# Optimization experiments

Hardware: AMD Instinct MI355X
Metric: run time of the kernel (lower is better)

Reference implementation:

```python
"""One layer of a hybrid autoregressive decoder trunk.

Token-mixing sub-layer: an HGRN2 gated linear recurrence branch (state expansion,
learned per-layer forget-gate lower bound, output gate) and a multi-head latent
attention branch (DeepSeek-V3 style: low-rank q and kv compression, decoupled
rotary key) run in parallel on the same normalised, adaLN-modulated input. Both
branches come from ONE combined input projection. Each branch is projected to
D_MODEL, the branches are merged with per-channel sigmoid gates computed from the
input, and one output projection follows. Channel-mixing sub-layer: dense SwiGLU.
Every sub-layer uses sandwich RMSNorm (pre and post) and adaLN shift/scale/gate
from a per-sequence conditioning vector c.

Inputs:  x (BATCH, SEQ, D_MODEL) float32, c (BATCH, D_MODEL) float32,
         positions (BATCH, SEQ) int32, plus learned parameters.
Output:  (BATCH, SEQ, D_MODEL).
"""
import jax, jax.numpy as jnp
from jax import lax
import numpy as np

D_MODEL = 2048
BATCH = 1
SEQ = 8192
DEPTH = 1

HG_HEADS = 16
HG_KDIM = 128
HG_VDIM = D_MODEL // HG_HEADS
HG_FDIM = HG_HEADS * HG_KDIM
HG_VWIDTH = HG_HEADS * HG_VDIM
HG_CHUNK = 64
MLA_HEADS = 16
Q_LORA = 512
KV_LORA = 512
QK_NOPE = 128
QK_ROPE = 64
V_DIM = 128
QK_DIM = QK_NOPE + QK_ROPE
ROPE_THETA = 10000.0
ATTN_BLOCK = 128
FF_MULT = 256
D_FF = ((8 * D_MODEL + 3 * FF_MULT - 1) // (3 * FF_MULT)) * FF_MULT
N_MOD = 6
EPS = 1e-6
IN_SIZES = (HG_FDIM, HG_FDIM, HG_VWIDTH, HG_VWIDTH,
            Q_LORA, KV_LORA, QK_ROPE,
            D_MODEL, D_MODEL)
IN_WIDTH = sum(IN_SIZES)


def rmsnorm(x, w):
    xf = x.astype(jnp.float32)
    y = xf * lax.rsqrt(jnp.mean(xf * xf, axis=-1, keepdims=True) + EPS)
    return (y * w.astype(jnp.float32)).astype(x.dtype)


def rope_tables(positions):
    inv_freq = ROPE_THETA ** (-jnp.arange(0, QK_ROPE, 2, dtype=jnp.float32) / QK_ROPE)
    ang = positions.astype(jnp.float32)[..., None] * inv_freq
    return jnp.cos(ang), jnp.sin(ang)


def apply_rope(t, cos, sin):
    cos = cos.astype(t.dtype)
    sin = sin.astype(t.dtype)
    t1, t2 = jnp.split(t, 2, axis=-1)
    return jnp.concatenate([t1 * cos - t2 * sin, t2 * cos + t1 * sin], axis=-1)


def hgrn2_chunked(q, k, v, g):
    """Chunkwise gated linear recurrence.
    S_t = diag(exp(g_t)) S_{t-1} + k_t^T v_t ;  o_t = S_t^T q_t.
    q, k, g: (B, S, H, K); v: (B, S, H, V); float32. Returns (B, S, H, V)."""
    B, S, H, K = q.shape
    V = v.shape[-1]
    C = HG_CHUNK
    nc = S // C

    def to_chunks(t):
        return t.reshape(B, nc, C, H, t.shape[-1]).transpose(1, 0, 3, 2, 4)

    tri = jnp.tril(jnp.ones((C, C), dtype=bool))[:, :, None]

    def step(state, inp):
        qc, kc, vc, gc = inp
        b = jnp.cumsum(gc, axis=2)
        o_inter = jnp.einsum('bhck,bhkv->bhcv', qc * jnp.exp(b), state)
        diff = b[:, :, :, None, :] - b[:, :, None, :, :]
        decay = jnp.exp(jnp.where(tri, diff, -jnp.inf))
        scores = jnp.einsum('bhtsk,bhsk->bhts', qc[:, :, :, None, :] * decay, kc)
        o_intra = jnp.einsum('bhts,bhsv->bhtv', scores, vc)
        b_last = b[:, :, -1:, :]
        state = (jnp.exp(b_last[:, :, 0, :])[..., None] * state
                 + jnp.einsum('bhck,bhcv->bhkv', kc * jnp.exp(b_last - b), vc))
        return state, o_inter + o_intra

    s0 = jnp.zeros((B, H, K, V), jnp.float32)
    _, o = lax.scan(step, s0, (to_chunks(q), to_chunks(k), to_chunks(v), to_chunks(g)))
    return o.transpose(1, 0, 3, 2, 4).reshape(B, S, H, V)


def causal_block_attention(q, k, v):
    """Dense causal softmax attention swept in ATTN_BLOCK-query blocks.
    q, k: (B, S, H, QK_DIM); v: (B, S, H, V_DIM). Returns (B, S, H, V_DIM)."""
    B, S, H, Dq = q.shape
    nb = S // ATTN_BLOCK
    qb = q.reshape(B, nb, ATTN_BLOCK, H, Dq).transpose(1, 0, 2, 3, 4)
    k_pos = jnp.arange(S)
    scale = QK_DIM ** -0.5

    def one_block(args):
        q_blk, blk = args
        s = jnp.einsum('bqhd,bkhd->bhqk', q_blk, k,
                       preferred_element_type=jnp.float32) * scale
        q_pos = blk * ATTN_BLOCK + jnp.arange(ATTN_BLOCK)
        s = jnp.where(k_pos[None, :] <= q_pos[:, None], s, -jnp.inf)
        p = jax.nn.softmax(s, axis=-1).astype(v.dtype)
        return jnp.einsum('bhqk,bkhd->bqhd', p, v)

    out = lax.map(one_block, (qb, jnp.arange(nb)))
    return out.transpose(1, 0, 2, 3, 4).reshape(B, S, H, v.shape[-1])


def token_mixer(h, cos, sin, lb, w_in, g_hg_out, w_o_hg, g_q_lora, w_uq,
                g_kv_lora, w_ukv, w_o_mla, w_out):
    B, S, _ = h.shape
    dt = h.dtype
    f32 = jnp.float32
    split_idx = tuple(int(i) for i in np.cumsum(IN_SIZES)[:-1])
    hq, hf, hi, hg, cq, ckv, kr, gate_a, gate_b = jnp.split(h @ w_in, split_idx, axis=-1)

    q = jax.nn.silu(hq.astype(f32)).reshape(B, S, HG_HEADS, HG_KDIM)
    f = lb + (1.0 - lb) * jax.nn.sigmoid(hf.astype(f32))
    log_f = jnp.log(f).reshape(B, S, HG_HEADS, HG_KDIM)
    k = (1.0 - f).reshape(B, S, HG_HEADS, HG_KDIM)
    v = hi.astype(f32).reshape(B, S, HG_HEADS, HG_VDIM)
    o = hgrn2_chunked(q, k, v, log_f)
    o = rmsnorm(o, g_hg_out) * jax.nn.silu(hg.astype(f32)).reshape(B, S, HG_HEADS, HG_VDIM)
    y_a = o.reshape(B, S, HG_VWIDTH).astype(dt) @ w_o_hg

    q_m = (rmsnorm(cq, g_q_lora) @ w_uq).reshape(B, S, MLA_HEADS, QK_DIM)
    q_nope, q_rope = jnp.split(q_m, [QK_NOPE], axis=-1)
    kv = (rmsnorm(ckv, g_kv_lora) @ w_ukv).reshape(B, S, MLA_HEADS, QK_NOPE + V_DIM)
    k_nope, v_m = jnp.split(kv, [QK_NOPE], axis=-1)
    q_rope = apply_rope(q_rope, cos[:, :, None, :], sin[:, :, None, :])
    k_rope = apply_rope(kr, cos, sin)
    q_full = jnp.concatenate([q_nope, q_rope], axis=-1)
    k_full = jnp.concatenate(
        [k_nope, jnp.broadcast_to(k_rope[:, :, None, :], (B, S, MLA_HEADS, QK_ROPE))], axis=-1)
    att = causal_block_attention(q_full, k_full, v_m)
    y_b = att.reshape(B, S, MLA_HEADS * V_DIM) @ w_o_mla

    merged = jax.nn.sigmoid(gate_a) * y_a + jax.nn.sigmoid(gate_b) * y_b
    return merged @ w_out


def swiglu(h, w_gate_up, w_down):
    gate, up = jnp.split(h @ w_gate_up, 2, axis=-1)
    return (jax.nn.silu(gate) * up) @ w_down


def setup_inputs(seed: int = 0) -> dict:
    key = jax.random.key(seed)
    ks = jax.random.split(key, 24)
    f32 = jnp.float32

    def nrm(k, shape, scale):
        return jax.random.normal(k, shape, f32) * scale

    def gain(k, shape):
        return 1.0 + 0.02 * jax.random.normal(k, shape, f32)

    L = DEPTH
    x = jax.random.normal(ks[0], (BATCH, SEQ, D_MODEL), f32)
    c = jax.random.normal(ks[1], (BATCH, D_MODEL), f32)
    offset = jax.random.randint(ks[2], (BATCH, 1), 0, 4096, dtype=jnp.int32)
    positions = (jnp.arange(SEQ, dtype=jnp.int32)[None, :] + offset).astype(jnp.int32)
    return {
        "x": x,
        "c": c,
        "positions": positions,
        "w_ada": nrm(ks[3], (L, D_MODEL, N_MOD * D_MODEL), 0.5 * D_MODEL ** -0.5),
        "b_ada": nrm(ks[4], (L, N_MOD * D_MODEL), 0.01),
        "g_pre_mix": gain(ks[5], (L, D_MODEL)),
        "w_in": nrm(ks[6], (L, D_MODEL, IN_WIDTH), D_MODEL ** -0.5),
        "lb_logits": nrm(ks[7], (DEPTH + 1, HG_FDIM), 0.1),
        "g_hg_out": gain(ks[8], (L, HG_VDIM)),
        "w_o_hg": nrm(ks[9], (L, HG_VWIDTH, D_MODEL), HG_VWIDTH ** -0.5),
        "g_q_lora": gain(ks[10], (L, Q_LORA)),
        "w_uq": nrm(ks[11], (L, Q_LORA, MLA_HEADS * QK_DIM), Q_LORA ** -0.5),
        "g_kv_lora": gain(ks[12], (L, KV_LORA)),
        "w_ukv": nrm(ks[13], (L, KV_LORA, MLA_HEADS * (QK_NOPE + V_DIM)), KV_LORA ** -0.5),
        "w_o_mla": nrm(ks[14], (L, MLA_HEADS * V_DIM, D_MODEL), (MLA_HEADS * V_DIM) ** -0.5),
        "w_out": nrm(ks[15], (L, D_MODEL, D_MODEL), D_MODEL ** -0.5),
        "g_post_mix": gain(ks[16], (L, D_MODEL)),
        "g_pre_ffn": gain(ks[17], (L, D_MODEL)),
        "w_gate_up": nrm(ks[18], (L, D_MODEL, 2 * D_FF), D_MODEL ** -0.5),
        "w_down": nrm(ks[19], (L, D_FF, D_MODEL), D_FF ** -0.5),
        "g_post_ffn": gain(ks[20], (L, D_MODEL)),
    }


def reference(x, c, positions, w_ada, b_ada, g_pre_mix, w_in, lb_logits, g_hg_out,
              w_o_hg, g_q_lora, w_uq, g_kv_lora, w_ukv, w_o_mla, w_out, g_post_mix,
              g_pre_ffn, w_gate_up, w_down, g_post_ffn):
    lb_all = jnp.cumsum(jax.nn.softmax(lb_logits.astype(jnp.float32), axis=0), axis=0)
    cos, sin = rope_tables(positions)
    for l in range(DEPTH):
        mod = jax.nn.silu(c) @ w_ada[l] + b_ada[l]
        sh_m, sc_m, ga_m, sh_f, sc_f, ga_f = jnp.split(mod[:, None, :], N_MOD, axis=-1)
        h = rmsnorm(x, g_pre_mix[l]) * (1.0 + sc_m) + sh_m
        y = token_mixer(h, cos, sin, lb_all[l], w_in[l], g_hg_out[l], w_o_hg[l],
                        g_q_lora[l], w_uq[l], g_kv_lora[l], w_ukv[l], w_o_mla[l], w_out[l])
        x = x + ga_m * rmsnorm(y, g_post_mix[l])
        h = rmsnorm(x, g_pre_ffn[l]) * (1.0 + sc_f) + sh_f
        y = swiglu(h, w_gate_up[l], w_down[l])
        x = x + ga_f * rmsnorm(y, g_post_ffn[l])
    return x
```

## Files before the change

### kernel.hip

```cpp
#include <hip/hip_runtime.h>
#include <hip/hip_bf16.h>
#include <hip/hip_fp16.h>
#include <cstdio>
#include <cstdint>

typedef unsigned short bf16_t;
typedef unsigned short f16_t;

constexpr int S = 8192, D = 2048, H = 16, HK = 128, HV = 128;
constexpr int QL = 512, KVL = 512, NOPE = 128, ROPE = 64, VD = 128, QKD = 192;
constexpr int DFF = 5632, NMOD = 6;
constexpr int IN_W = 13376, IN_WP = 13568;
constexpr int UQ_W = 3072, UKV_W = 4096, GU_W = 11264;
constexpr float EPS = 1e-6f;
constexpr float QSCALE = 0.07216878364870322f * 1.4426950408889634f;

constexpr size_t MiB = 1u << 20;
constexpr size_t WS_CTL = 0;
constexpr size_t WS_MOD = 1 * MiB;
constexpr size_t WS_LB = 1 * MiB + 64 * 1024;
constexpr size_t WS_DG = 1 * MiB + 128 * 1024;
constexpr size_t WS_ROPE = 2 * MiB;
constexpr size_t WS_SSQ = 4 * MiB;
constexpr size_t WS_SSKV = 5 * MiB;
// ... 489 lines not shown
    for (int r = 0; r < 16; ++r) { const int orow = crow(r, hi);
#pragma unroll
        for (int d0 = 0; d0 < 4; ++d0) { const float v = o[d0][r] * rli[r]; const float vn = __shfl_xor(v, 1);
            if ((r32 & 1) == 0) *(unsigned*)(Ow + (size_t)orow * LDQ + d0 * 32 + r32) = cvtpk(v, vn); } }
    WAIT_BAR();
#undef RESC
#undef KBASE
#undef MASKT
#undef STEP
}
#undef DMA16
#undef DMA_K
#undef DMA_V
#undef DMA_R
#undef WAIT_BAR
__device__ __forceinline__ BlockRef make_ref(int h, int qb, bf16_t* qn, const bf16_t* qr, const bf16_t* kn, const bf16_t* vm) {
    BlockRef r; r.Qn = qn + (size_t)qb * QB * LDQ + h * 128; r.Qr = qr + (size_t)qb * QB * LDR + h * 64; r.K = kn + h * 128; r.V = vm + h * 128; r.O = qn + (size_t)qb * QB * LDQ + h * 128; r.P0 = qb * QB; return r;
}
__device__ __forceinline__ void phase(char* lds, LAS3 unsigned char* lds3, bf16_t* qn, const bf16_t* qr, const bf16_t* kn, const bf16_t* kr, const bf16_t* vm, int vcu, int G) {
    constexpr int NITEMS = H * 16;
    for (int L = vcu; L < NITEMS; L += G) {
        const int h = L >> 4, x = L & 15;
        block(make_ref(h, x, qn, qr, kn, vm), kr, lds, lds3);
        block(make_ref(h, 31 - x, qn, qr, kn, vm), kr, lds, lds3);
    }
}
#undef KSWZ
#undef LAS3
#undef SBAR
}
namespace hg {
typedef short bf16x8 __attribute__((ext_vector_type(8)));
typedef short s16x4 __attribute__((ext_vector_type(4)));
typedef float f32x16 __attribute__((ext_vector_type(16)));
typedef float f32x4 __attribute__((ext_vector_type(4)));
typedef unsigned u32x4 __attribute__((ext_vector_type(4)));
typedef unsigned u32x2 __attribute__((ext_vector_type(2)));
typedef _Float16 f16x8 __attribute__((ext_vector_type(8)));
#define LAS3 __attribute__((address_space(3)))
#define KSWZ(row, colB) ((row) * 256 + ((colB) ^ (((row) & 7) << 4)))
#define SBAR() __builtin_amdgcn_sched_barrier(0)
constexpr int O_QES = 0, O_KES = 16384, O_KET = 32768, O_V = 49152, O_ST = 65536, O_BL = 98304, O_SEG = 131072, O_DL = 133120, O_END = 133632;
constexpr int LD = 2048;
__device__ __forceinline__ int crow(int r, int hi) { return (r & 3) + 8 * (r >> 2) + 4 * hi; }
__device__ __forceinline__ unsigned cvtpk(float lo, float hi) { unsigned r; asm volatile("v_cvt_pk_bf16_f32 %0, %1, %2" : "=v"(r) : "v"(lo), "v"(hi)); return r; }
__device__ __forceinline__ int v_rd_base(int lane) { return ((lane & 3) << 3) | (((lane >> 2) & 3) << 6) | (((lane >> 4) & 1) << 5) | (((lane >> 5) & 1) << 8); }

struct Ptrs { const bf16_t* qh; const f16_t* g16; const bf16_t* v; bf16_t* og; const float* ghg; float* U; float* Dg; };

template <bool OUT>
__device__ __forceinline__ void unit(char* lds, LAS3 unsigned char* lds3, const Ptrs& P, int h, int grp) {
    const int tid = threadIdx.x, wid = __builtin_amdgcn_readfirstlane(tid >> 6), lane = tid & 63, r32 = lane & 31, hi = lane >> 5;
    const int tb = wid & 1, vq = wid >> 1;
    const size_t colh = (size_t)h * 128;
    const int vkk = wid * 8 + ((lane & 31) >> 2), vk = (vkk & ~0xC) | ((vkk & 4) << 1) | ((vkk & 8) >> 1);
    const int voff0 = vk * LD + (lane >> 5) * 32 + (lane & 3) * 8;
    const int vb = (int)(uintptr_t)lds + O_V + v_rd_base(lane) + vq * 512;
    f32x16 Sf[2];
    float gsum[16];
#pragma unroll
    for (int j = 0; j < 16; ++j) gsum[j] = 0.f;
    if (OUT) {
        const float* Sin = P.U + ((size_t)(grp * 16 + h) * 128) * 128;
#pragma unroll
        for (int i = 0; i < 2; ++i)
#pragma unroll
            for (int r = 0; r < 16; ++r) Sf[i][r] = Sin[(size_t)(32 * (2 * tb + i) + crow(r, hi)) * 128 + 32 * vq + r32];
    } else { Sf[0] = f32x16{}; Sf[1] = f32x16{}; }
#define WRITE_ST() do { _Pragma("unroll") for (int i = 0; i < 2; ++i) _Pragma("unroll") for (int g = 0; g < 4; ++g) { const int row = 32 * vq + r32, ch = 4 * (2 * tb + i) + g; \
        u32x2 w; w.x = cvtpk(Sf[i][4 * g], Sf[i][4 * g + 1]); w.y = cvtpk(Sf[i][4 * g + 2], Sf[i][4 * g + 3]); \
        *(u32x2*)(lds + O_ST + row * 256 + ((ch * 16) ^ ((row & 7) << 4)) + 8 * hi) = w; } } while (0)
    if (OUT) WRITE_ST();
    for (int c = 0; c < 8; ++c) {
        const size_t tok0 = (size_t)grp * 512 + c * 64;
        { const bf16_t* s_ = P.v + tok0 * LD + colh;
          __builtin_amdgcn_global_load_lds((const unsigned*)(s_ + voff0), (LAS3 unsigned*)(lds3 + O_V + wid * 2048), 16, 0, 0);
          __builtin_amdgcn_global_load_lds((const unsigned*)(s_ + voff0 + 64), (LAS3 unsigned*)(lds3 + O_V + wid * 2048 + 1024), 16, 0, 0); }
        { const int k = tid & 127, qd = tid >> 7; const f16_t* gp = P.g16 + (tok0 + 16 * qd) * LD + colh + k; float cs = 0.f; float* bl = (float*)(lds + O_BL) + (16 * qd) * 128 + k;
          float gv[16];
#pragma unroll
          for (int i = 0; i < 16; ++i) gv[i] = h2f(gp[(size_t)i * LD]);
#pragma unroll
          for (int i = 0; i < 16; ++i) { cs += gv[i]; bl[i * 128] = cs; }
          ((float*)(lds + O_SEG))[qd * 128 + k] = cs; }
        __syncthreads();
        { const int t = tid >> 3, kc = (tid & 7) * 16, qd = t >> 4; float b[16];
          const float* bl = (const float*)(lds + O_BL) + t * 128 + kc; const float* sg = (const float*)(lds + O_SEG) + kc;
#pragma unroll
          for (int j4 = 0; j4 < 4; ++j4) { f32x4 x = *(const f32x4*)(bl + 4 * j4);
              if (qd > 0) x += *(const f32x4*)(sg + 4 * j4); if (qd > 1) x += *(const f32x4*)(sg + 128 + 4 * j4); if (qd > 2) x += *(const f32x4*)(sg + 256 + 4 * j4);
              b[4 * j4] = x[0]; b[4 * j4 + 1] = x[1]; b[4 * j4 + 2] = x[2]; b[4 * j4 + 3] = x[3]; }
          const f16x8 g0 = *(const f16x8*)(P.g16 + (tok0 + t) * LD + colh + kc), g1 = *(const f16x8*)(P.g16 + (tok0 + t) * LD + colh + kc + 8);
          float ke[16], qe[16];
#pragma unroll
          for (int j = 0; j < 16; ++j) { const float gl = (float)(j < 8 ? g0[j] : g1[j - 8]); ke[j] = (1.f - __expf(gl)) * __expf(-b[j]); }
          if (OUT) { const bf16x8 q0 = *(const bf16x8*)(P.qh + (tok0 + t) * LD + colh + kc), q1 = *(const bf16x8*)(P.qh + (tok0 + t) * LD + colh + kc + 8);
#pragma unroll
              for (int j = 0; j < 16; ++j) qe[j] = bf2f((bf16_t)(j < 8 ? q0[j] : q1[j - 8])) * __expf(b[j]);
              u32x4 w0 = {cvtpk(qe[0], qe[1]), cvtpk(qe[2], qe[3]), cvtpk(qe[4], qe[5]), cvtpk(qe[6], qe[7])}, w1 = {cvtpk(qe[8], qe[9]), cvtpk(qe[10], qe[11]), cvtpk(qe[12], qe[13]), cvtpk(qe[14], qe[15])};
              *(u32x4*)(lds + O_QES + KSWZ(t, kc * 2)) = w0; *(u32x4*)(lds + O_QES + KSWZ(t, kc * 2 + 16)) = w1;
              u32x4 k0 = {cvtpk(ke[0], ke[1]), cvtpk(ke[2], ke[3]), cvtpk(ke[4], ke[5]), cvtpk(ke[6], ke[7])}, k1 = {cvtpk(ke[8], ke[9]), cvtpk(ke[10], ke[11]), cvtpk(ke[12], ke[13]), cvtpk(ke[14], ke[15])};
              *(u32x4*)(lds + O_KES + KSWZ(t, kc * 2)) = k0; *(u32x4*)(lds + O_KES + KSWZ(t, kc * 2 + 16)) = k1; }
          { char* kt = lds + O_KET + (t >> 4) * 4096 + kc * 32 + ((t >> 3) & 1) * 16 + (t & 7) * 2;
#pragma unroll
            for (int j = 0; j < 16; ++j) *(unsigned short*)(kt + j * 32) = f2bf(ke[j]); }
          if (t == 63) {
#pragma unroll
              for (int j = 0; j < 16; ++j) { ((float*)(lds + O_DL))[kc + j] = __expf(b[j]); gsum[j] += b[j]; } } }
        asm volatile("s_waitcnt vmcnt(0)" ::: "memory");
        __syncthreads();
        bf16x8 vf[4];
        { s16x4 lo[4], hh[4];
#pragma unroll
          for (int ks = 0; ks < 4; ++ks) { asm volatile("ds_read_b64_tr_b16 %0, %1 offset:%2" : "=&v"(lo[ks]) : "v"(vb), "i"(ks * 4096) : "memory"); asm volatile("ds_read_b64_tr_b16 %0, %1 offset:%2" : "=&v"(hh[ks]) : "v"(vb), "i"(ks * 4096 + 2048) : "memory"); }
          asm volatile("s_waitcnt lgkmcnt(0)" ::: "memory"); SBAR();
#pragma unroll
          for (int ks = 0; ks < 4; ++ks) vf[ks] = (bf16x8){lo[ks][0], lo[ks][1], lo[ks][2], lo[ks][3], hh[ks][0], hh[ks][1], hh[ks][2], hh[ks][3]}; }
        f32x16 o = f32x16{};
        if (OUT) {
            bf16x8 qr[8];
#pragma unroll
            for (int ks = 0; ks < 8; ++ks) qr[ks] = *(const bf16x8*)(lds + O_QES + KSWZ(32 * tb + r32, (ks * 16 + hi * 8) * 2));
            f32x16 p0 = f32x16{}, p1 = f32x16{};
#pragma unroll
            for (int ks = 0; ks < 8; ++ks) p0 = __builtin_amdgcn_mfma_f32_32x32x16_bf16(*(const bf16x8*)(lds + O_KES + KSWZ(r32, (ks * 16 + hi * 8) * 2)), qr[ks], p0, 0, 0, 0);
// ... 11 lines not shown
        auto r0 = __builtin_amdgcn_permlane32_swap(a0, b0, false, false); auto r1 = __builtin_amdgcn_permlane32_swap(a1, b1, false, false); \
        u32x4 w = {r0[0], r1[0], r0[1], r1[1]}; OUTF = *reinterpret_cast<bf16x8*>(&w); } while (0)
            PK4(p0, 0, pa0); PK4(p0, 8, pa1); PK4(p1, 0, pa2); PK4(p1, 8, pa3);
#undef PK4
            o = __builtin_amdgcn_mfma_f32_32x32x16_bf16(pa0, vf[0], o, 0, 0, 0); o = __builtin_amdgcn_mfma_f32_32x32x16_bf16(pa1, vf[1], o, 0, 0, 0);
            o = __builtin_amdgcn_mfma_f32_32x32x16_bf16(pa2, vf[2], o, 0, 0, 0); o = __builtin_amdgcn_mfma_f32_32x32x16_bf16(pa3, vf[3], o, 0, 0, 0);
#pragma unroll
            for (int ks = 0; ks < 8; ++ks) o = __builtin_amdgcn_mfma_f32_32x32x16_bf16(qr[ks], *(const bf16x8*)(lds + O_ST + KSWZ(32 * vq + r32, (ks * 16 + hi * 8) * 2)), o, 0, 0, 0);
        }
#pragma unroll
        for (int i = 0; i < 2; ++i) { const int kb = 2 * tb + i; f32x16 acc = f32x16{};
#pragma unroll
            for (int ks = 0; ks < 4; ++ks) acc = __builtin_amdgcn_mfma_f32_32x32x16_bf16(*(const bf16x8*)(lds + O_KET + ks * 4096 + (32 * kb + r32) * 32 + hi * 16), vf[ks], acc, 0, 0, 0);
#pragma unroll
            for (int r = 0; r < 16; ++r) Sf[i][r] = ((const float*)(lds + O_DL))[32 * kb + crow(r, hi)] * (Sf[i][r] + acc[r]); }
        __syncthreads();
        if (OUT) {
            WRITE_ST();
            { float* ot = (float*)(lds + O_BL);
#pragma unroll
              for (int r = 0; r < 16; ++r) ot[(32 * tb + crow(r, hi)) * 128 + 32 * vq + r32] = o[r]; }
            __syncthreads();
            { const int t = tid >> 3, vc = (tid & 7) * 16; const float* ot = (const float*)(lds + O_BL) + t * 128 + vc; float x[16]; float ss = 0.f;
#pragma unroll
              for (int j4 = 0; j4 < 4; ++j4) { const f32x4 y = *(const f32x4*)(ot + 4 * j4); x[4 * j4] = y[0]; x[4 * j4 + 1] = y[1]; x[4 * j4 + 2] = y[2]; x[4 * j4 + 3] = y[3]; ss += (y[0] * y[0] + y[1] * y[1]) + (y[2] * y[2] + y[3] * y[3]); }
              ss += __shfl_xor(ss, 1); ss += __shfl_xor(ss, 2); ss += __shfl_xor(ss, 4);
              const float rstd = rsqrtf(ss * (1.f / 128.f) + EPS);
              bf16_t* op = P.og + (tok0 + t) * LD + colh + vc; const bf16x8 e0 = *(const bf16x8*)op, e1 = *(const bf16x8*)(op + 8);
#pragma unroll
              for (int j = 0; j < 16; ++j) x[j] = x[j] * rstd * P.ghg[vc + j] * bf2f((bf16_t)(j < 8 ? e0[j] : e1[j - 8]));
              u32x4 w0 = {cvtpk(x[0], x[1]), cvtpk(x[2], x[3]), cvtpk(x[4], x[5]), cvtpk(x[6], x[7])}, w1 = {cvtpk(x[8], x[9]), cvtpk(x[10], x[11]), cvtpk(x[12], x[13]), cvtpk(x[14], x[15])};
              *(u32x4*)op = w0; *(u32x4*)(op + 8) = w1; }
            __syncthreads();
        }
    }
    if (!OUT) {
        float* Uo = P.U + ((size_t)(grp * 16 + h) * 128) * 128;
#pragma unroll
        for (int i = 0; i < 2; ++i)
#pragma unroll
            for (int r = 0; r < 16; ++r) Uo[(size_t)(32 * (2 * tb + i) + crow(r, hi)) * 128 + 32 * vq + r32] = Sf[i][r];
        if ((tid >> 3) == 63) { const int kc = (tid & 7) * 16;
#pragma unroll
            for (int j = 0; j < 16; ++j) P.Dg[(size_t)(grp * 16 + h) * 128 + kc + j] = __expf(gsum[j]); }
    }
#undef WRITE_ST
}
template <bool OUT> __device__ __forceinline__ void phase(char* lds, LAS3 unsigned char* lds3, const Ptrs& P, int vcu, int G) {
    for (int u = vcu; u < 256; u += G) unit<OUT>(lds, lds3, P, u >> 4, u & 15);
}
// ... 79 lines not shown
            else XB_SPIN(xb_ld(&bar[XB_TOPGEN]) == tg, bar);
            __builtin_amdgcn_fence(__ATOMIC_ACQUIRE, "agent");
            xb_add(&bar[XB_XGEN(b.x)], 1u);
            asm volatile("s_waitcnt vmcnt(0)" ::: "memory");
        } else {
            XB_SPIN(xb_ld(&bar[XB_XGEN(b.x)]) == gen, bar);
            __builtin_amdgcn_fence(__ATOMIC_ACQUIRE, "agent");
            asm volatile("s_waitcnt vmcnt(0)" ::: "memory");
        }
    }
    __syncthreads();
}

struct Args { const void* in[21]; float* out; unsigned char* ws; int ph_lo, ph_hi; };

template <int MAP> __device__ __forceinline__ void p0_transpose_item(const float* W, int K, int N, int NP, const float* scale, bf16_t* WT, LAS float* scr, int item, int lane) {
    const int nblk = NP / 32, kb = item / nblk, nb = item % nblk, k0 = 64 * kb, n0 = 32 * nb;
    const int nn = n0 + (lane & 31); const int sc = MAP == 0 ? src_in(nn) : MAP == 1 ? src_uq(nn) : MAP == 2 ? src_gu(nn) : nn;
#pragma unroll 8
    for (int i = 0; i < 32; ++i) { const int kk = 2 * i + (lane >> 5); float v = 0.f; if (sc >= 0) v = W[(size_t)(k0 + kk) * N + sc]; if (scale) v *= scale[k0 + kk]; scr[kk * 33 + (lane & 31)] = v; }
    LDS_WAIT(); asm volatile("" ::: "memory");
    const int c = lane & 7;
#pragma unroll
    for (int j = 0; j < 4; ++j) { const int n = (lane >> 3) + 8 * j; const LAS float* s = scr + (8 * c) * 33 + n;
        v4u o; o.x = pk2(s[0 * 33], s[1 * 33]); o.y = pk2(s[2 * 33], s[3 * 33]); o.z = pk2(s[4 * 33], s[5 * 33]); o.w = pk2(s[6 * 33], s[7 * 33]);
        *(GAS v4u*)(WT + (size_t)(n0 + n) * K + k0 + 8 * c) = o; }
    LDS_WAIT(); asm volatile("" ::: "memory");
}
__device__ __forceinline__ void p0_prologue(const Args& a, LAS unsigned char* lds, int vcu, int G, int wave, int lane, int tid) {
    unsigned char* ws = a.ws;
    { LAS float* scr = (LAS float*)(lds + wave * 16384);
      const int gw = vcu * NWAVES + wave, NGW = G * NWAVES;
      constexpr int I_IN = (D / 64) * (IN_WP / 32), I_SQ = (D / 64) * (D / 32), I_UQ = (QL / 64) * (UQ_W / 32), I_UKV = (KVL / 64) * (UKV_W / 32), I_GU = (D / 64) * (GU_W / 32), I_DN = (DFF / 64) * (D / 32);
      constexpr int NITEMS = I_IN + 3 * I_SQ + I_UQ + I_UKV + I_GU + I_DN;
      for (int it = gw; it < NITEMS; it += NGW) { int r = it;
          if (r < I_IN) { p0_transpose_item<0>((const float*)a.in[6], D, IN_W, IN_WP, nullptr, (bf16_t*)(ws + WS_WIN), scr, r, lane); continue; } r -= I_IN;
          if (r < I_GU) { p0_transpose_item<2>((const float*)a.in[18], D, GU_W, GU_W, nullptr, (bf16_t*)(ws + WS_WGU), scr, r, lane); continue; } r -= I_GU;
          if (r < I_DN) { p0_transpose_item<3>((const float*)a.in[19], DFF, D, D, nullptr, (bf16_t*)(ws + WS_WDN), scr, r, lane); continue; } r -= I_DN;
          if (r < I_SQ) { p0_transpose_item<3>((const float*)a.in[9], D, D, D, nullptr, (bf16_t*)(ws + WS_WOHG), scr, r, lane); continue; } r -= I_SQ;
          if (r < I_SQ) { p0_transpose_item<3>((const float*)a.in[14], D, D, D, nullptr, (bf16_t*)(ws + WS_WOMLA), scr, r, lane); continue; } r -= I_SQ;
          if (r < I_SQ) { p0_transpose_item<3>((const float*)a.in[15], D, D, D, nullptr, (bf16_t*)(ws + WS_WOUT), scr, r, lane); continue; } r -= I_SQ;
          if (r < I_UQ) { p0_transpose_item<1>((const float*)a.in[11], QL, UQ_W, UQ_W, (const float*)a.in[10], (bf16_t*)(ws + WS_WUQ), scr, r, lane); continue; } r -= I_UQ;
          p0_transpose_item<3>((const float*)a.in[13], KVL, UKV_W, UKV_W, (const float*)a.in[12], (bf16_t*)(ws + WS_WUKV), scr, r, lane);
      } }
    __syncthreads();
    { const int gt = vcu * NTHREADS + tid, NGT = G * NTHREADS; const int* pos = (const int*)a.in[2]; float* rope = (float*)(ws + WS_ROPE);
      for (int i = gt; i < S * 32; i += NGT) { const int t = i >> 5, j = i & 31; const float inv = (float)pow(10000.0, -(double)(2 * j) / 64.0); const float ang = (float)pos[t] * inv;
          rope[2 * i] = (float)cos((double)ang); rope[2 * i + 1] = (float)sin((double)ang); }
      if (gt < 2048) { const float* ll = (const float*)a.in[7]; const float x0 = ll[gt], x1 = ll[2048 + gt], m = fmaxf(x0, x1); const float e0 = expf(x0 - m), e1 = expf(x1 - m); ((float*)(ws + WS_LB))[gt] = e0 / (e0 + e1); } }
    { LAS float* sc = (LAS float*)lds; LAS float* part = (LAS float*)(lds + 8192);
      const float* c = (const float*)a.in[1]; const float* w_ada = (const float*)a.in[3]; const float* b_ada = (const float*)a.in[4];
      for (int i = tid; i < D; i += NTHREADS) { const float cv = c[i]; sc[i] = cv / (1.f + expf(-cv)); }
      __syncthreads();
      for (int cb = vcu; cb < (NMOD * D) / 48; cb += G) {
          const int rg = tid / 12, cg = tid % 12; f32x4 acc = {0.f, 0.f, 0.f, 0.f};
          if (rg < 42) { const float* wp = w_ada + (size_t)cb * 48 + cg * 4;
              for (int r = rg; r < D; r += 42) { const f32x4 w = *(const f32x4*)(wp + (size_t)r * (NMOD * D)); acc += w * sc[r]; }
              *(LAS f32x4*)(part + rg * 48 + cg * 4) = acc; }
          __syncthreads();
          if (tid < 48) { float s = 0.f; for (int r = 0; r < 42; ++r) s += part[r * 48 + tid]; ((float*)(ws + WS_MOD))[cb * 48 + tid] = s + b_ada[cb * 48 + tid]; }
          __syncthreads();
      } }
}
__device__ __forceinline__ void p1_rows_h(const Args& a, int gw, int NGW, int lane) {
    const float* x = (const float*)a.in[0]; const float* g = (const float*)a.in[5]; const float* mod = (const float*)(a.ws + WS_MOD); bf16_t* h = (bf16_t*)(a.ws + WS_H);
    for (int row = gw; row < S; row += NGW) {
        const f32x4* xr = (const f32x4*)(x + (size_t)row * D) + lane; f32x4 v[8]; float ss = 0.f;
#pragma unroll
        for (int j = 0; j < 8; ++j) { v[j] = xr[64 * j]; ss += (v[j][0] * v[j][0] + v[j][1] * v[j][1]) + (v[j][2] * v[j][2] + v[j][3] * v[j][3]); }
        const float rstd = rsqrtf(wave_sum(ss) * (1.f / D) + EPS);
        v2u* o = (v2u*)(h + (size_t)row * D) + lane;
#pragma unroll
// ... 31 lines not shown

__global__ void __launch_bounds__(NTHREADS, 2) fwd(Args a) {
    extern __shared__ __attribute__((aligned(16))) unsigned char lds_raw[];
    LAS unsigned char* lds = (LAS unsigned char*)lds_raw;
    const int tid = threadIdx.x, lane = tid & 63, wave = __builtin_amdgcn_readfirstlane(tid >> 6);
    const int G = gridDim.x, bx = blockIdx.x, vcu = (G % 8 == 0) ? (bx % 8) * (G / 8) + bx / 8 : bx;
    const int gw = vcu * NWAVES + wave, NGW = G * NWAVES;
    unsigned char* ws = a.ws;
    const int lo = a.ph_lo, hi = a.ph_hi;
    volatile LAS unsigned* MISC = (volatile LAS unsigned*)(lds + MISC_OFF);
    if (tid < 16) MISC[tid] = 0u;
    __syncthreads();
    XcdBarrier bar = xcd_barrier_post((unsigned*)(ws + WS_CTL) + CW_BAR, MISC + 8);
#define IN(k) (lo <= (k) && (k) < hi)
#define BAR_AFTER(k) do { if (IN(k) && IN((k) + 1)) xcd_barrier(bar); } while (0)
    const hg::Ptrs hp{(const bf16_t*)(ws + WS_QH), (const f16_t*)(ws + WS_G16), (const bf16_t*)(ws + WS_V), (bf16_t*)(ws + WS_OG), (const float*)a.in[8], (float*)(ws + WS_U), (float*)(ws + WS_DG)};
    if (IN(0)) p0_prologue(a, lds, vcu, G, wave, lane, tid);
    BAR_AFTER(0);
    if (IN(1)) p1_rows_h(a, gw, NGW, lane);
    BAR_AFTER(1);
    if (IN(2)) {
        pg8::Gemm g{(const bf16_t*)(ws + WS_H), (const bf16_t*)(ws + WS_WIN), S, IN_WP, D}; pg8::StaticOrder So; So.init(S, IN_WP, G, bx);
        pg8::EpiIn E{(bf16_t*)(ws + WS_QH), (bf16_t*)(ws + WS_G16), (bf16_t*)(ws + WS_V), (bf16_t*)(ws + WS_OG), (bf16_t*)(ws + WS_SA), (bf16_t*)(ws + WS_SB), (bf16_t*)(ws + WS_CQ), (bf16_t*)(ws + WS_CKV), (bf16_t*)(ws + WS_KR),
                     (const float*)(ws + WS_LB), (const float*)(ws + WS_ROPE), (float*)(ws + WS_SSQ), (float*)(ws + WS_SSKV)};
        pg8::gemm_phase<pg8::EpiIn, pg8::StaticOrder, true, true>(lds, g, So, E);
    }
    BAR_AFTER(2);
    if (IN(3)) {
        { pg8::Gemm g{(const bf16_t*)(ws + WS_CQ), (const bf16_t*)(ws + WS_WUQ), S, UQ_W, QL}; pg8::StaticOrder So; So.init(S, UQ_W, G, bx);
          pg8::EpiUq E{(bf16_t*)(ws + WS_QN), (bf16_t*)(ws + WS_QR), (const float*)(ws + WS_SSQ), (const float*)(ws + WS_ROPE), QSCALE, EPS};
          pg8::gemm_phase<pg8::EpiUq, pg8::StaticOrder, true, true>(lds, g, So, E); }
        { pg8::Gemm g{(const bf16_t*)(ws + WS_CKV), (const bf16_t*)(ws + WS_WUKV), S, UKV_W, KVL}; pg8::StaticOrder So; So.init(S, UKV_W, G, bx);
          pg8::EpiUkv E{(bf16_t*)(ws + WS_KN), (bf16_t*)a.out, (const float*)(ws + WS_SSKV), EPS};
          pg8::gemm_phase<pg8::EpiUkv, pg8::StaticOrder, true, true>(lds, g, So, E); }
        hg::phase<false>((char*)lds_raw, lds, hp, vcu, G);
    }
    BAR_AFTER(3);
    if (IN(4)) hg::scan_phase((float*)(ws + WS_U), (const float*)(ws + WS_DG), vcu * NTHREADS + tid, G * NTHREADS);
    BAR_AFTER(4);
    if (IN(5)) {
        att::phase((char*)lds_raw, lds, (bf16_t*)(ws + WS_QN), (const bf16_t*)(ws + WS_QR), (const bf16_t*)(ws + WS_KN), (const bf16_t*)(ws + WS_KR), (const bf16_t*)a.out, vcu, G);
        hg::phase<true>((char*)lds_raw, lds, hp, vcu, G);
    }
    BAR_AFTER(5);
    if (IN(6)) {
        { pg8::Gemm g{(const bf16_t*)(ws + WS_OG), (const bf16_t*)(ws + WS_WOHG), S, D, D}; pg8::StaticOrder So; So.init(S, D, G, bx);
          pg8::EpiYa E{(float*)(ws + WS_YAS), (const bf16_t*)(ws + WS_SA)};
          pg8::gemm_phase<pg8::EpiYa, pg8::StaticOrder, true, true>(lds, g, So, E); }
        { pg8::Gemm g{(const bf16_t*)(ws + WS_QN), (const bf16_t*)(ws + WS_WOMLA), S, D, D}; pg8::StaticOrder So; So.init(S, D, G, bx);
          pg8::EpiYb E{(const float*)(ws + WS_YAS), (const bf16_t*)(ws + WS_SB), (bf16_t*)(ws + WS_MERGED)};
          pg8::gemm_phase<pg8::EpiYb, pg8::StaticOrder, true, true>(lds, g, So, E); }
    }
    BAR_AFTER(6);
    if (IN(7)) {
        pg8::Gemm g{(const bf16_t*)(ws + WS_MERGED), (const bf16_t*)(ws + WS_WOUT), S, D, D}; pg8::StaticOrder So; So.init(S, D, G, bx);
        pg8::EpiF32SS E{(float*)(ws + WS_Y), (float*)(ws + WS_SSY)};
        pg8::gemm_phase<pg8::EpiF32SS, pg8::StaticOrder, true, true>(lds, g, So, E);
    }
    BAR_AFTER(7);
    if (IN(8)) p9_rows_mid(a, gw, NGW, lane);
    BAR_AFTER(8);
    if (IN(9)) {
        pg8::Gemm g{(const bf16_t*)(ws + WS_H), (const bf16_t*)(ws + WS_WGU), S, GU_W, D}; pg8::StaticOrder So; So.init(S, GU_W, G, bx);
        pg8::EpiGu E{(bf16_t*)(ws + WS_ACT), DFF};
        pg8::gemm_phase<pg8::EpiGu, pg8::StaticOrder, true, true>(lds, g, So, E);
    }
    BAR_AFTER(9);
    if (IN(10)) {
        pg8::Gemm g{(const bf16_t*)(ws + WS_ACT), (const bf16_t*)(ws + WS_WDN), S, D, DFF}; pg8::StaticOrder So; So.init(S, D, G, bx);
        pg8::EpiF32SS E{(float*)(ws + WS_Y2), (float*)(ws + WS_SSY2)};
        pg8::gemm_phase<pg8::EpiF32SS, pg8::StaticOrder, true, true>(lds, g, So, E);
    }
    BAR_AFTER(10);
    if (IN(11)) p12_rows_final(a, gw, NGW, lane);
#undef IN
#undef BAR_AFTER
}
extern "C" void kernel_launch(void* const* d_in, const int* in_sizes, int n_in, void* d_out, int out_size, void* d_ws, size_t ws_size, hipStream_t stream) {
    static int grid = 0;
    if (grid == 0) {
// ... 17 lines not shown
```

Before: 1.907 ms.

## Restructure HGRN2 chunk loop with shuffle prefix sums and prefetch, vectorize prologue transposes

The HGRN2 chunk loop now computes gate cumulative sums with in-register shuffle scans plus a per-wave segment table in LDS. This replaces the two-pass LDS scan and drops one block barrier. Next-chunk gate, q and V loads are prefetched while the current chunk is still being computed, and some __syncthreads are replaced by lighter waitcnt barriers. The weight-transpose prologue moves to 64-wide tiles with vector loads, the rope table uses sincos, and the adaLN matvec is unrolled to batch its loads. Duplicate-phase probe hooks behind PROBE_DUP are also added, but they are off by default.

```diff
diff --git a/kernel.hip b/kernel.hip
--- a/kernel.hip
+++ b/kernel.hip
@@ -1,3 +1,6 @@
+#ifndef PROBE_DUP
+#define PROBE_DUP 0
+#endif
 #include <hip/hip_runtime.h>
 #include <hip/hip_bf16.h>
 #include <hip/hip_fp16.h>
@@ -527,15 +530,15 @@
 #undef DMA_V
 #undef DMA_R
 #undef WAIT_BAR
-__device__ __forceinline__ BlockRef make_ref(int h, int qb, bf16_t* qn, const bf16_t* qr, const bf16_t* kn, const bf16_t* vm) {
-    BlockRef r; r.Qn = qn + (size_t)qb * QB * LDQ + h * 128; r.Qr = qr + (size_t)qb * QB * LDR + h * 64; r.K = kn + h * 128; r.V = vm + h * 128; r.O = qn + (size_t)qb * QB * LDQ + h * 128; r.P0 = qb * QB; return r;
-}
-__device__ __forceinline__ void phase(char* lds, LAS3 unsigned char* lds3, bf16_t* qn, const bf16_t* qr, const bf16_t* kn, const bf16_t* kr, const bf16_t* vm, int vcu, int G) {
+__device__ __forceinline__ BlockRef make_ref(int h, int qb, const bf16_t* qn, const bf16_t* qr, const bf16_t* kn, const bf16_t* vm, bf16_t* ob) {
+    BlockRef r; r.Qn = qn + (size_t)qb * QB * LDQ + h * 128; r.Qr = qr + (size_t)qb * QB * LDR + h * 64; r.K = kn + h * 128; r.V = vm + h * 128; r.O = ob + (size_t)qb * QB * LDQ + h * 128; r.P0 = qb * QB; return r;
+}
+__device__ __forceinline__ void phase(char* lds, LAS3 unsigned char* lds3, const bf16_t* qn, const bf16_t* qr, const bf16_t* kn, const bf16_t* kr, const bf16_t* vm, bf16_t* ob, int vcu, int G) {
     constexpr int NITEMS = H * 16;
     for (int L = vcu; L < NITEMS; L += G) {
         const int h = L >> 4, x = L & 15;
-        block(make_ref(h, x, qn, qr, kn, vm), kr, lds, lds3);
-        block(make_ref(h, 31 - x, qn, qr, kn, vm), kr, lds, lds3);
+        block(make_ref(h, x, qn, qr, kn, vm, ob), kr, lds, lds3);
+        block(make_ref(h, 31 - x, qn, qr, kn, vm, ob), kr, lds, lds3);
     }
 }
 #undef KSWZ
@@ -559,7 +562,7 @@
 __device__ __forceinline__ unsigned cvtpk(float lo, float hi) { unsigned r; asm volatile("v_cvt_pk_bf16_f32 %0, %1, %2" : "=v"(r) : "v"(lo), "v"(hi)); return r; }
 __device__ __forceinline__ int v_rd_base(int lane) { return ((lane & 3) << 3) | (((lane >> 2) & 3) << 6) | (((lane >> 4) & 1) << 5) | (((lane >> 5) & 1) << 8); }
 
-struct Ptrs { const bf16_t* qh; const f16_t* g16; const bf16_t* v; bf16_t* og; const float* ghg; float* U; float* Dg; };
+struct Ptrs { const bf16_t* qh; const f16_t* g16; const bf16_t* v; const bf16_t* og; bf16_t* og_out; const float* ghg; float* U; float* Dg; };
 
 template <bool OUT>
 __device__ __forceinline__ void unit(char* lds, LAS3 unsigned char* lds3, const Ptrs& P, int h, int grp) {
@@ -584,30 +587,37 @@
         u32x2 w; w.x = cvtpk(Sf[i][4 * g], Sf[i][4 * g + 1]); w.y = cvtpk(Sf[i][4 * g + 2], Sf[i][4 * g + 3]); \
         *(u32x2*)(lds + O_ST + row * 256 + ((ch * 16) ^ ((row & 7) << 4)) + 8 * hi) = w; } } while (0)
     if (OUT) WRITE_ST();
+#define BAR_L() asm volatile("s_waitcnt lgkmcnt(0)\n\ts_barrier" ::: "memory")
+#define BAR_VL() asm volatile("s_waitcnt vmcnt(0) lgkmcnt(0)\n\ts_barrier" ::: "memory")
+#define DMA_V(tok) do { const bf16_t* s_ = P.v + (size_t)(tok) * LD + colh; \
+        __builtin_amdgcn_global_load_lds((const unsigned*)(s_ + voff0), (LAS3 unsigned*)(lds3 + O_V + wid * 2048), 16, 0, 0); \
+        __builtin_amdgcn_global_load_lds((const unsigned*)(s_ + voff0 + 64), (LAS3 unsigned*)(lds3 + O_V + wid * 2048 + 1024), 16, 0, 0); } while (0)
+    const int t = tid >> 3, kc = (tid & 7) * 16, tl = lane >> 3;
+    const size_t grow = ((size_t)grp * 512 + t) * LD + colh + kc;
+    f16x8 g0 = *(const f16x8*)(P.g16 + grow), g1 = *(const f16x8*)(P.g16 + grow + 8);
+    bf16x8 q0 = {}, q1 = {};
+    if (OUT) { q0 = *(const bf16x8*)(P.qh + grow); q1 = *(const bf16x8*)(P.qh + grow + 8); }
+    DMA_V((size_t)grp * 512);
     for (int c = 0; c < 8; ++c) {
         const size_t tok0 = (size_t)grp * 512 + c * 64;
-        { const bf16_t* s_ = P.v + tok0 * LD + colh;
-          __builtin_amdgcn_global_load_lds((const unsigned*)(s_ + voff0), (LAS3 unsigned*)(lds3 + O_V + wid * 2048), 16, 0, 0);
-          __builtin_amdgcn_global_load_lds((const unsigned*)(s_ + voff0 + 64), (LAS3 unsigned*)(lds3 + O_V + wid * 2048 + 1024), 16, 0, 0); }
-        { const int k = tid & 127, qd = tid >> 7; const f16_t* gp = P.g16 + (tok0 + 16 * qd) * LD + colh + k; float cs = 0.f; float* bl = (float*)(lds + O_BL) + (16 * qd) * 128 + k;
-          float gv[16];
-#pragma unroll
-          for (int i = 0; i < 16; ++i) gv[i] = h2f(gp[(size_t)i * LD]);
-#pragma unroll
-          for (int i = 0; i < 16; ++i) { cs += gv[i]; bl[i * 128] = cs; }
-          ((float*)(lds + O_SEG))[qd * 128 + k] = cs; }
-        __syncthreads();
-        { const int t = tid >> 3, kc = (tid & 7) * 16, qd = t >> 4; float b[16];
-          const float* bl = (const float*)(lds + O_BL) + t * 128 + kc; const float* sg = (const float*)(lds + O_SEG) + kc;
-#pragma unroll
-          for (int j4 = 0; j4 < 4; ++j4) { f32x4 x = *(const f32x4*)(bl + 4 * j4);
-              if (qd > 0) x += *(const f32x4*)(sg + 4 * j4); if (qd > 1) x += *(const f32x4*)(sg + 128 + 4 * j4); if (qd > 2) x += *(const f32x4*)(sg + 256 + 4 * j4);
-              b[4 * j4] = x[0]; b[4 * j4 + 1] = x[1]; b[4 * j4 + 2] = x[2]; b[4 * j4 + 3] = x[3]; }
-          const f16x8 g0 = *(const f16x8*)(P.g16 + (tok0 + t) * LD + colh + kc), g1 = *(const f16x8*)(P.g16 + (tok0 + t) * LD + colh + kc + 8);
-          float ke[16], qe[16];
-#pragma unroll
-          for (int j = 0; j < 16; ++j) { const float gl = (float)(j < 8 ? g0[j] : g1[j - 8]); ke[j] = (1.f - __expf(gl)) * __expf(-b[j]); }
-          if (OUT) { const bf16x8 q0 = *(const bf16x8*)(P.qh + (tok0 + t) * LD + colh + kc), q1 = *(const bf16x8*)(P.qh + (tok0 + t) * LD + colh + kc + 8);
+        float gl[16], b[16];
+#pragma unroll
+        for (int j = 0; j < 16; ++j) { gl[j] = (float)(j < 8 ? g0[j] : g1[j - 8]); b[j] = gl[j]; }
+#pragma unroll
+        for (int j = 0; j < 16; ++j) { float y = __shfl_up(b[j], 8); if (tl >= 1) b[j] += y; y = __shfl_up(b[j], 16); if (tl >= 2) b[j] += y; y = __shfl_up(b[j], 32); if (tl >= 4) b[j] += y; }
+        if (tl == 7) { float* sg = (float*)(lds + O_SEG) + wid * 128 + kc;
+#pragma unroll
+            for (int j4 = 0; j4 < 4; ++j4) *(f32x4*)(sg + 4 * j4) = (f32x4){b[4 * j4], b[4 * j4 + 1], b[4 * j4 + 2], b[4 * j4 + 3]}; }
+        BAR_L();
+        { const float* sg = (const float*)(lds + O_SEG) + kc;
+#pragma unroll
+          for (int w = 0; w < 7; ++w) if (w < wid) {
+#pragma unroll
+              for (int j4 = 0; j4 < 4; ++j4) { const f32x4 x = *(const f32x4*)(sg + w * 128 + 4 * j4); b[4 * j4] += x[0]; b[4 * j4 + 1] += x[1]; b[4 * j4 + 2] += x[2]; b[4 * j4 + 3] += x[3]; } } }
+        { float ke[16];
+#pragma unroll
+          for (int j = 0; j < 16; ++j) ke[j] = (1.f - __expf(gl[j])) * __expf(-b[j]);
+          if (OUT) { float qe[16];
 #pragma unroll
               for (int j = 0; j < 16; ++j) qe[j] = bf2f((bf16_t)(j < 8 ? q0[j] : q1[j - 8])) * __expf(b[j]);
               u32x4 w0 = {cvtpk(qe[0], qe[1]), cvtpk(qe[2], qe[3]), cvtpk(qe[4], qe[5]), cvtpk(qe[6], qe[7])}, w1 = {cvtpk(qe[8], qe[9]), cvtpk(qe[10], qe[11]), cvtpk(qe[12], qe[13]), cvtpk(qe[14], qe[15])};
@@ -620,8 +630,11 @@
           if (t == 63) {
 #pragma unroll
               for (int j = 0; j < 16; ++j) { ((float*)(lds + O_DL))[kc + j] = __expf(b[j]); gsum[j] += b[j]; } } }
-        asm volatile("s_waitcnt vmcnt(0)" ::: "memory");
-        __syncthreads();
+        BAR_VL();
+        bf16x8 e0 = {}, e1 = {};
+        if (OUT) { e0 = *(const bf16x8*)(P.og + grow + (size_t)c * 64 * LD); e1 = *(const bf16x8*)(P.og + grow + (size_t)c * 64 * LD + 8); }
+        if (c < 7) { const size_t nx = grow + (size_t)(c + 1) * 64 * LD; g0 = *(const f16x8*)(P.g16 + nx); g1 = *(const f16x8*)(P.g16 + nx + 8);
+            if (OUT) { q0 = *(const bf16x8*)(P.qh + nx); q1 = *(const bf16x8*)(P.qh + nx + 8); } }
         bf16x8 vf[4];
         { s16x4 lo[4], hh[4];
 #pragma unroll
@@ -663,26 +676,31 @@
             for (int ks = 0; ks < 4; ++ks) acc = __builtin_amdgcn_mfma_f32_32x32x16_bf16(*(const bf16x8*)(lds + O_KET + ks * 4096 + (32 * kb + r32) * 32 + hi * 16), vf[ks], acc, 0, 0, 0);
 #pragma unroll
             for (int r = 0; r < 16; ++r) Sf[i][r] = ((const float*)(lds + O_DL))[32 * kb + crow(r, hi)] * (Sf[i][r] + acc[r]); }
-        __syncthreads();
+        BAR_L();
+        if (!OUT) { if (c < 7) DMA_V(tok0 + 64); }
         if (OUT) {
             WRITE_ST();
             { float* ot = (float*)(lds + O_BL);
 #pragma unroll
               for (int r = 0; r < 16; ++r) ot[(32 * tb + crow(r, hi)) * 128 + 32 * vq + r32] = o[r]; }
-            __syncthreads();
-            { const int t = tid >> 3, vc = (tid & 7) * 16; const float* ot = (const float*)(lds + O_BL) + t * 128 + vc; float x[16]; float ss = 0.f;
+            BAR_L();
+            { const int vc = kc; const float* ot = (const float*)(lds + O_BL) + t * 128 + vc; float x[16]; float ss = 0.f;
 #pragma unroll
               for (int j4 = 0; j4 < 4; ++j4) { const f32x4 y = *(const f32x4*)(ot + 4 * j4); x[4 * j4] = y[0]; x[4 * j4 + 1] = y[1]; x[4 * j4 + 2] = y[2]; x[4 * j4 + 3] = y[3]; ss += (y[0] * y[0] + y[1] * y[1]) + (y[2] * y[2] + y[3] * y[3]); }
               ss += __shfl_xor(ss, 1); ss += __shfl_xor(ss, 2); ss += __shfl_xor(ss, 4);
               const float rstd = rsqrtf(ss * (1.f / 128.f) + EPS);
-              bf16_t* op = P.og + (tok0 + t) * LD + colh + vc; const bf16x8 e0 = *(const bf16x8*)op, e1 = *(const bf16x8*)(op + 8);
+              bf16_t* op = P.og_out + (tok0 + t) * LD + colh + vc;
 #pragma unroll
               for (int j = 0; j < 16; ++j) x[j] = x[j] * rstd * P.ghg[vc + j] * bf2f((bf16_t)(j < 8 ? e0[j] : e1[j - 8]));
+              if (c < 7) DMA_V(tok0 + 64);
               u32x4 w0 = {cvtpk(x[0], x[1]), cvtpk(x[2], x[3]), cvtpk(x[4], x[5]), cvtpk(x[6], x[7])}, w1 = {cvtpk(x[8], x[9]), cvtpk(x[10], x[11]), cvtpk(x[12], x[13]), cvtpk(x[14], x[15])};
               *(u32x4*)op = w0; *(u32x4*)(op + 8) = w1; }
-            __syncthreads();
         }
     }
+    BAR_VL();
+#undef BAR_L
+#undef BAR_VL
+#undef DMA_V
     if (!OUT) {
         float* Uo = P.U + ((size_t)(grp * 16 + h) * 128) * 128;
 #pragma unroll
@@ -792,24 +810,39 @@
 
 struct Args { const void* in[21]; float* out; unsigned char* ws; int ph_lo, ph_hi; };
 
+template <int MAP> __device__ __forceinline__ int src_map(int n) { return MAP == 0 ? src_in(n) : MAP == 1 ? src_uq(n) : MAP == 2 ? src_gu(n) : n; }
 template <int MAP> __device__ __forceinline__ void p0_transpose_item(const float* W, int K, int N, int NP, const float* scale, bf16_t* WT, LAS float* scr, int item, int lane) {
-    const int nblk = NP / 32, kb = item / nblk, nb = item % nblk, k0 = 64 * kb, n0 = 32 * nb;
-    const int nn = n0 + (lane & 31); const int sc = MAP == 0 ? src_in(nn) : MAP == 1 ? src_uq(nn) : MAP == 2 ? src_gu(nn) : nn;
-#pragma unroll 8
-    for (int i = 0; i < 32; ++i) { const int kk = 2 * i + (lane >> 5); float v = 0.f; if (sc >= 0) v = W[(size_t)(k0 + kk) * N + sc]; if (scale) v *= scale[k0 + kk]; scr[kk * 33 + (lane & 31)] = v; }
+    const int nblk = NP / 64, kb = item / nblk, nb = item % nblk, k0 = 64 * kb, n0 = 64 * nb;
+    const int nq = (lane & 15) * 4, kr = lane >> 4;
+    const int s0 = src_map<MAP>(n0 + nq), s1 = src_map<MAP>(n0 + nq + 1), s2 = src_map<MAP>(n0 + nq + 2), s3 = src_map<MAP>(n0 + nq + 3);
+    f32x4 v[16];
+    if (__all(s0 >= 0 && s1 == s0 + 1 && s2 == s0 + 2 && s3 == s0 + 3)) {
+#pragma unroll
+        for (int i = 0; i < 16; ++i) v[i] = *(const f32x4*)(W + (size_t)(k0 + 4 * i + kr) * N + s0);
+    } else {
+#pragma unroll
+        for (int i = 0; i < 16; ++i) { const float* wr = W + (size_t)(k0 + 4 * i + kr) * N; v[i][0] = s0 >= 0 ? wr[s0] : 0.f; v[i][1] = s1 >= 0 ? wr[s1] : 0.f; v[i][2] = s2 >= 0 ? wr[s2] : 0.f; v[i][3] = s3 >= 0 ? wr[s3] : 0.f; }
+    }
+    if (scale) {
+#pragma unroll
+        for (int i = 0; i < 16; ++i) v[i] *= scale[k0 + 4 * i + kr]; }
+#pragma unroll
+    for (int i = 0; i < 16; ++i)
+#pragma unroll
+        for (int q = 0; q < 4; ++q) scr[(nq + q) * 65 + 4 * i + kr] = v[i][q];
     LDS_WAIT(); asm volatile("" ::: "memory");
     const int c = lane & 7;
 #pragma unroll
-    for (int j = 0; j < 4; ++j) { const int n = (lane >> 3) + 8 * j; const LAS float* s = scr + (8 * c) * 33 + n;
-        v4u o; o.x = pk2(s[0 * 33], s[1 * 33]); o.y = pk2(s[2 * 33], s[3 * 33]); o.z = pk2(s[4 * 33], s[5 * 33]); o.w = pk2(s[6 * 33], s[7 * 33]);
+    for (int j = 0; j < 8; ++j) { const int n = (lane >> 3) + 8 * j; const LAS float* s = scr + n * 65 + 8 * c;
+        v4u o; o.x = pk2(s[0], s[1]); o.y = pk2(s[2], s[3]); o.z = pk2(s[4], s[5]); o.w = pk2(s[6], s[7]);
         *(GAS v4u*)(WT + (size_t)(n0 + n) * K + k0 + 8 * c) = o; }
     LDS_WAIT(); asm volatile("" ::: "memory");
 }
 __device__ __forceinline__ void p0_prologue(const Args& a, LAS unsigned char* lds, int vcu, int G, int wave, int lane, int tid) {
     unsigned char* ws = a.ws;
-    { LAS float* scr = (LAS float*)(lds + wave * 16384);
+    { LAS float* scr = (LAS float*)(lds + wave * 16640);
       const int gw = vcu * NWAVES + wave, NGW = G * NWAVES;
-      constexpr int I_IN = (D / 64) * (IN_WP / 32), I_SQ = (D / 64) * (D / 32), I_UQ = (QL / 64) * (UQ_W / 32), I_UKV = (KVL / 64) * (UKV_W / 32), I_GU = (D / 64) * (GU_W / 32), I_DN = (DFF / 64) * (D / 32);
+      constexpr int I_IN = (D / 64) * (IN_WP / 64), I_SQ = (D / 64) * (D / 64), I_UQ = (QL / 64) * (UQ_W / 64), I_UKV = (KVL / 64) * (UKV_W / 64), I_GU = (D / 64) * (GU_W / 64), I_DN = (DFF / 64) * (D / 64);
       constexpr int NITEMS = I_IN + 3 * I_SQ + I_UQ + I_UKV + I_GU + I_DN;
       for (int it = gw; it < NITEMS; it += NGW) { int r = it;
           if (r < I_IN) { p0_transpose_item<0>((const float*)a.in[6], D, IN_W, IN_WP, nullptr, (bf16_t*)(ws + WS_WIN), scr, r, lane); continue; } r -= I_IN;
@@ -823,8 +856,9 @@
       } }
     __syncthreads();
     { const int gt = vcu * NTHREADS + tid, NGT = G * NTHREADS; const int* pos = (const int*)a.in[2]; float* rope = (float*)(ws + WS_ROPE);
-      for (int i = gt; i < S * 32; i += NGT) { const int t = i >> 5, j = i & 31; const float inv = (float)pow(10000.0, -(double)(2 * j) / 64.0); const float ang = (float)pos[t] * inv;
-          rope[2 * i] = (float)cos((double)ang); rope[2 * i + 1] = (float)sin((double)ang); }
+      const int j = gt & 31; const float inv = (float)pow(10000.0, -(double)(2 * j) / 64.0);
+      for (int i = gt; i < S * 32; i += NGT) { const int t = i >> 5; const float ang = (float)pos[t] * inv; double sn, cs; sincos((double)ang, &sn, &cs);
+          rope[2 * i] = (float)cs; rope[2 * i + 1] = (float)sn; }
       if (gt < 2048) { const float* ll = (const float*)a.in[7]; const float x0 = ll[gt], x1 = ll[2048 + gt], m = fmaxf(x0, x1); const float e0 = expf(x0 - m), e1 = expf(x1 - m); ((float*)(ws + WS_LB))[gt] = e0 / (e0 + e1); } }
     { LAS float* sc = (LAS float*)lds; LAS float* part = (LAS float*)(lds + 8192);
       const float* c = (const float*)a.in[1]; const float* w_ada = (const float*)a.in[3]; const float* b_ada = (const float*)a.in[4];
@@ -833,7 +867,11 @@
       for (int cb = vcu; cb < (NMOD * D) / 48; cb += G) {
           const int rg = tid / 12, cg = tid % 12; f32x4 acc = {0.f, 0.f, 0.f, 0.f};
           if (rg < 42) { const float* wp = w_ada + (size_t)cb * 48 + cg * 4;
-              for (int r = rg; r < D; r += 42) { const f32x4 w = *(const f32x4*)(wp + (size_t)r * (NMOD * D)); acc += w * sc[r]; }
+              for (int r0 = rg; r0 < D; r0 += 42 * 7) { f32x4 w[7];
+#pragma unroll
+                  for (int u = 0; u < 7; ++u) { const int r = r0 + 42 * u; w[u] = r < D ? *(const f32x4*)(wp + (size_t)r * (NMOD * D)) : (f32x4){0.f, 0.f, 0.f, 0.f}; }
+#pragma unroll
+                  for (int u = 0; u < 7; ++u) { const int r = r0 + 42 * u; if (r < D) acc += w[u] * sc[r]; } }
               *(LAS f32x4*)(part + rg * 48 + cg * 4) = acc; }
           __syncthreads();
           if (tid < 48) { float s = 0.f; for (int r = 0; r < 42; ++r) s += part[r * 48 + tid]; ((float*)(ws + WS_MOD))[cb * 48 + tid] = s + b_ada[cb * 48 + tid]; }
@@ -895,8 +933,11 @@
     XcdBarrier bar = xcd_barrier_post((unsigned*)(ws + WS_CTL) + CW_BAR, MISC + 8);
 #define IN(k) (lo <= (k) && (k) < hi)
 #define BAR_AFTER(k) do { if (IN(k) && IN((k) + 1)) xcd_barrier(bar); } while (0)
-    const hg::Ptrs hp{(const bf16_t*)(ws + WS_QH), (const f16_t*)(ws + WS_G16), (const bf16_t*)(ws + WS_V), (bf16_t*)(ws + WS_OG), (const float*)a.in[8], (float*)(ws + WS_U), (float*)(ws + WS_DG)};
+    const hg::Ptrs hp{(const bf16_t*)(ws + WS_QH), (const f16_t*)(ws + WS_G16), (const bf16_t*)(ws + WS_V), (const bf16_t*)(ws + WS_OG), (bf16_t*)(ws + WS_OG), (const float*)a.in[8], (float*)(ws + WS_U), (float*)(ws + WS_DG)};
     if (IN(0)) p0_prologue(a, lds, vcu, G, wave, lane, tid);
+#if PROBE_DUP == 100
+    if (IN(0)) { __syncthreads(); p0_prologue(a, lds, vcu, G, wave, lane, tid); }
+#endif
     BAR_AFTER(0);
     if (IN(1)) p1_rows_h(a, gw, NGW, lane);
     BAR_AFTER(1);
@@ -905,6 +946,9 @@
         pg8::EpiIn E{(bf16_t*)(ws + WS_QH), (bf16_t*)(ws + WS_G16), (bf16_t*)(ws + WS_V), (bf16_t*)(ws + WS_OG), (bf16_t*)(ws + WS_SA), (bf16_t*)(ws + WS_SB), (bf16_t*)(ws + WS_CQ), (bf16_t*)(ws + WS_CKV), (bf16_t*)(ws + WS_KR),
                      (const float*)(ws + WS_LB), (const float*)(ws + WS_ROPE), (float*)(ws + WS_SSQ), (float*)(ws + WS_SSKV)};
         pg8::gemm_phase<pg8::EpiIn, pg8::StaticOrder, true, true>(lds, g, So, E);
+#if PROBE_DUP == 102
+        pg8::gemm_phase<pg8::EpiIn, pg8::StaticOrder, true, true>(lds, g, So, E);
+#endif
     }
     BAR_AFTER(2);
     if (IN(3)) {
@@ -915,12 +959,21 @@
           pg8::EpiUkv E{(bf16_t*)(ws + WS_KN), (bf16_t*)a.out, (const float*)(ws + WS_SSKV), EPS};
           pg8::gemm_phase<pg8::EpiUkv, pg8::StaticOrder, true, true>(lds, g, So, E); }
         hg::phase<false>((char*)lds_raw, lds, hp, vcu, G);
+#if PROBE_DUP == 103
+        hg::phase<false>((char*)lds_raw, lds, hp, vcu, G);
+#endif
     }
     BAR_AFTER(3);
     if (IN(4)) hg::scan_phase((float*)(ws + WS_U), (const float*)(ws + WS_DG), vcu * NTHREADS + tid, G * NTHREADS);
     BAR_AFTER(4);
     if (IN(5)) {
-        att::phase((char*)lds_raw, lds, (bf16_t*)(ws + WS_QN), (const bf16_t*)(ws + WS_QR), (const bf16_t*)(ws + WS_KN), (const bf16_t*)(ws + WS_KR), (const bf16_t*)a.out, vcu, G);
+#if PROBE_DUP == 105
+        att::phase((char*)lds_raw, lds, (bf16_t*)(ws + WS_QN), (const bf16_t*)(ws + WS_QR), (const bf16_t*)(ws + WS_KN), (const bf16_t*)(ws + WS_KR), (const bf16_t*)a.out, (bf16_t*)((unsigned char*)a.out + 32 * MiB), vcu, G);
+#endif
+        att::phase((char*)lds_raw, lds, (bf16_t*)(ws + WS_QN), (const bf16_t*)(ws + WS_QR), (const bf16_t*)(ws + WS_KN), (const bf16_t*)(ws + WS_KR), (const bf16_t*)a.out, (bf16_t*)(ws + WS_QN), vcu, G);
+#if PROBE_DUP == 106
+        { hg::Ptrs hp2 = hp; hp2.og_out = (bf16_t*)((unsigned char*)a.out + 32 * MiB); hg::phase<true>((char*)lds_raw, lds, hp2, vcu, G); }
+#endif
         hg::phase<true>((char*)lds_raw, lds, hp, vcu, G);
     }
     BAR_AFTER(5);
@@ -945,6 +998,9 @@
         pg8::Gemm g{(const bf16_t*)(ws + WS_H), (const bf16_t*)(ws + WS_WGU), S, GU_W, D}; pg8::StaticOrder So; So.init(S, GU_W, G, bx);
         pg8::EpiGu E{(bf16_t*)(ws + WS_ACT), DFF};
         pg8::gemm_phase<pg8::EpiGu, pg8::StaticOrder, true, true>(lds, g, So, E);
+#if PROBE_DUP == 109
+        pg8::gemm_phase<pg8::EpiGu, pg8::StaticOrder, true, true>(lds, g, So, E);
+#endif
     }
     BAR_AFTER(9);
     if (IN(10)) {
```

Measured after the change: 1.775 ms. -6.9%, faster.
